# Optimization experiments

Hardware: AMD Instinct MI355X
Metric: run time of the kernel (lower is better)

Reference implementation:

```python
import jax, jax.numpy as jnp
from jax import lax

D_MODEL = 1024
BATCH = 8
SEQ = 2048
DEPTH = 4
DEC_BATCH = 128
DEC_SEQ = 8
PAST_LEN = 8192

N_HEADS = 8
HEAD_DIM = 64
N_KV_HEADS = 2
GROUP = N_HEADS // N_KV_HEADS
ATTN_DIM = N_HEADS * HEAD_DIM
KV_DIM = N_KV_HEADS * HEAD_DIM
WINDOW = 128
Q_BLOCK = 128
CONV_DIM = D_MODEL // 4
CONV_K = 31
POOL_DIM = D_MODEL // 4
POOL_WINDOWS = (2, 4, 8, 16)
N_POOL_GROUPS = 4
POOL_GROUP_DIM = POOL_DIM // N_POOL_GROUPS
POOL_MAX = 16
IN_DIM = ATTN_DIM + 2 * KV_DIM + 2 * CONV_DIM + POOL_DIM
MIX_DIM = ATTN_DIM + CONV_DIM + POOL_DIM
D_FF = ((8 * D_MODEL // 3 + 127) // 128) * 128
RMS_EPS = 1e-6
LN_EPS = 1e-5
NEG_INF = -1e30


def rms_norm(x, g):
    xf = x.astype(jnp.float32)
    y = xf * lax.rsqrt(jnp.mean(xf * xf, axis=-1, keepdims=True) + RMS_EPS)
    return (y * g.astype(jnp.float32)).astype(x.dtype)


def layer_norm(x, g, b):
    xf = x.astype(jnp.float32)
    mu = jnp.mean(xf, axis=-1, keepdims=True)
    xc = xf - mu
    y = xc * lax.rsqrt(jnp.mean(xc * xc, axis=-1, keepdims=True) + LN_EPS)
    return (y * g.astype(jnp.float32) + b.astype(jnp.float32)).astype(x.dtype)


def swiglu(x, wg, wu, wd):
    return (jax.nn.silu(x @ wg) * (x @ wu)) @ wd


def alibi_slopes():
    return jnp.exp2(-8.0 * jnp.arange(1, N_HEADS + 1, dtype=jnp.float32) / N_HEADS)


def window_attention(q, k_ext, v_ext, sinks, pos0):
    B, T = q.shape[0], q.shape[1]
    bq = T if T <= Q_BLOCK else Q_BLOCK
    nb = T // bq
    span = WINDOW + bq
    kidx = jnp.arange(nb)[:, None] * bq + jnp.arange(span)[None, :]
    kb = k_ext[:, kidx]
    vb = v_ext[:, kidx]
    qb = q.reshape(B, nb, bq, N_KV_HEADS, GROUP, HEAD_DIM)
    scale = HEAD_DIM ** -0.5
    logits = jnp.einsum('bnqkgd,bnskd->bnkgqs', qb.astype(jnp.float32),
                        kb.astype(jnp.float32)) * scale
    t_pos = pos0 + jnp.arange(nb)[:, None] * bq + jnp.arange(bq)[None, :]
    s_pos = pos0 - WINDOW + kidx
    dist = t_pos[:, :, None] - s_pos[:, None, :]
    valid = (dist >= 0) & (dist < WINDOW) & (s_pos[:, None, :] >= 0)
    slopes = alibi_slopes().reshape(N_KV_HEADS, GROUP)
    bias = -slopes[None, :, :, None, None] * dist[:, None, None, :, :].astype(jnp.float32)
    logits = jnp.where(valid[:, None, None], logits + bias, NEG_INF)
    sink = sinks.astype(jnp.float32).reshape(N_KV_HEADS, GROUP)[None, None, :, :, None, None]
    m = jnp.maximum(jnp.max(logits, axis=-1, keepdims=True), sink)
    e = jnp.exp(logits - m)
    p = e / (jnp.sum(e, axis=-1, keepdims=True) + jnp.exp(sink - m))
    out = jnp.einsum('bnkgqs,bnskd->bnqkgd', p.astype(v_ext.dtype), vb)
    return out.reshape(B, T, ATTN_DIM)


def conv_module(g_ext, dw_w, dw_b, ln_g, ln_b, pw_w):
    c = lax.conv_general_dilated(g_ext, dw_w[:, None, :].astype(g_ext.dtype), (1,), 'VALID',
                                 dimension_numbers=('NWC', 'WIO', 'NWC'),
                                 feature_group_count=CONV_DIM) + dw_b
    c = layer_norm(c, ln_g, ln_b)
    return jax.nn.silu(c) @ pw_w


def pool_mixer(p_ext, pos0, pool_w, pool_scale):
    P = POOL_MAX - 1
    B, T = p_ext.shape[0], p_ext.shape[1] - P
    pf = p_ext.astype(jnp.float32)
    csum = jnp.cumsum(jnp.pad(pf, ((0, 0), (1, 0), (0, 0))), axis=1)
    cur = pf[:, P:]
    pos = pos0 + jnp.arange(T)
    diffs = []
    for g, w in enumerate(POOL_WINDOWS):
        sl = slice(g * POOL_GROUP_DIM, (g + 1) * POOL_GROUP_DIM)
        wsum = csum[:, P + 1:P + 1 + T, sl] - csum[:, P + 1 - w:P + 1 - w + T, sl]
        cnt = jnp.minimum(w, pos + 1).astype(jnp.float32)[None, :, None]
        diffs.append(wsum / cnt - cur[:, :, sl])
    d = jnp.stack(diffs, axis=2)
    out = jnp.einsum('btgc,gcd->btgd', d, pool_w.astype(jnp.float32)).reshape(B, T, POOL_DIM)
    return (out * pool_scale.astype(jnp.float32)).astype(p_ext.dtype)


def trunk_layer(x, k_buf, v_buf, conv_buf, pool_buf, pos0,
                norm_g, f1g, f1u, f1d, w_in, sinks, dw_w, dw_b, ln_g, ln_b, pw_w,
                pool_w, pool_scale, w_out, f2g, f2u, f2d):
    B, T = x.shape[0], x.shape[1]
    h = x + 0.5 * rms_norm(swiglu(rms_norm(x, norm_g[0]), f1g, f1u, f1d), norm_g[1])
    u = rms_norm(h, norm_g[2])
    z = u @ w_in
    o = 0
    q = z[..., o:o + ATTN_DIM].reshape(B, T, N_HEADS, HEAD_DIM); o += ATTN_DIM
    k = z[..., o:o + KV_DIM].reshape(B, T, N_KV_HEADS, HEAD_DIM); o += KV_DIM
    v = z[..., o:o + KV_DIM].reshape(B, T, N_KV_HEADS, HEAD_DIM); o += KV_DIM
    ga = z[..., o:o + CONV_DIM]; o += CONV_DIM
    gb = z[..., o:o + CONV_DIM]; o += CONV_DIM
    pu = z[..., o:o + POOL_DIM]
    k_ext = jnp.concatenate([k_buf, k], axis=1)
    v_ext = jnp.concatenate([v_buf, v], axis=1)
    attn = window_attention(q, k_ext, v_ext, sinks, pos0)
    g_ext = jnp.concatenate([conv_buf, ga * jax.nn.sigmoid(gb)], axis=1)
    conv = conv_module(g_ext, dw_w, dw_b, ln_g, ln_b, pw_w)
    p_ext = jnp.concatenate([pool_buf, pu], axis=1)
    pool = pool_mixer(p_ext, pos0, pool_w, pool_scale)
    mix = jnp.concatenate([attn, conv, pool], axis=-1) @ w_out
    h = h + rms_norm(mix, norm_g[3])
    y = h + 0.5 * rms_norm(swiglu(rms_norm(h, norm_g[4]), f2g, f2u, f2d), norm_g[5])
    return (y, k_ext[:, -WINDOW:], v_ext[:, -WINDOW:],
            g_ext[:, -(CONV_K - 1):], p_ext[:, -(POOL_MAX - 1):])


def setup_inputs(seed: int = 0) -> dict:
    key = jax.random.key(seed)
    ks = jax.random.split(key, 24)
    nrm = lambda k, s, sc: jax.random.normal(k, s, jnp.float32) * sc
    return {
        "x_prompt": nrm(ks[0], (BATCH, SEQ, D_MODEL), 1.0),
        "x_sample": nrm(ks[1], (DEC_BATCH, DEC_SEQ, D_MODEL), 1.0),
        "state_attn_k": nrm(ks[2], (DEPTH, DEC_BATCH, WINDOW, N_KV_HEADS, HEAD_DIM), 1.0),
        "state_attn_v": nrm(ks[3], (DEPTH, DEC_BATCH, WINDOW, N_KV_HEADS, HEAD_DIM), 1.0),
        "state_conv": nrm(ks[4], (DEPTH, DEC_BATCH, CONV_K - 1, CONV_DIM), 0.5),
        "state_pool": nrm(ks[5], (DEPTH, DEC_BATCH, POOL_MAX - 1, POOL_DIM), 1.0),
        "norm_g": 1.0 + nrm(ks[6], (DEPTH, 6, D_MODEL), 0.02),
        "ffn1_wg": nrm(ks[7], (DEPTH, D_MODEL, D_FF), D_MODEL ** -0.5),
        "ffn1_wu": nrm(ks[8], (DEPTH, D_MODEL, D_FF), D_MODEL ** -0.5),
        "ffn1_wd": nrm(ks[9], (DEPTH, D_FF, D_MODEL), D_FF ** -0.5),
        "w_in": nrm(ks[10], (DEPTH, D_MODEL, IN_DIM), D_MODEL ** -0.5),
        "attn_sinks": nrm(ks[11], (DEPTH, N_HEADS), 0.5),
        "conv_dw_w": nrm(ks[12], (DEPTH, CONV_K, CONV_DIM), CONV_K ** -0.5),
        "conv_dw_b": nrm(ks[13], (DEPTH, CONV_DIM), 0.02),
        "conv_ln_g": 1.0 + nrm(ks[14], (DEPTH, CONV_DIM), 0.02),
        "conv_ln_b": nrm(ks[15], (DEPTH, CONV_DIM), 0.02),
        "conv_pw_w": nrm(ks[16], (DEPTH, CONV_DIM, CONV_DIM), CONV_DIM ** -0.5),
        "pool_w": nrm(ks[17], (DEPTH, N_POOL_GROUPS, POOL_GROUP_DIM, POOL_GROUP_DIM), POOL_GROUP_DIM ** -0.5),
        "pool_scale": 1.0 + nrm(ks[18], (DEPTH, POOL_DIM), 0.1),
        "w_out": nrm(ks[19], (DEPTH, MIX_DIM, D_MODEL), MIX_DIM ** -0.5),
        "ffn2_wg": nrm(ks[20], (DEPTH, D_MODEL, D_FF), D_MODEL ** -0.5),
        "ffn2_wu": nrm(ks[21], (DEPTH, D_MODEL, D_FF), D_MODEL ** -0.5),
        "ffn2_wd": nrm(ks[22], (DEPTH, D_FF, D_MODEL), D_FF ** -0.5),
    }


def reference(x_prompt, x_sample, state_attn_k, state_attn_v, state_conv, state_pool,
              norm_g, ffn1_wg, ffn1_wu, ffn1_wd, w_in, attn_sinks, conv_dw_w, conv_dw_b,
              conv_ln_g, conv_ln_b, conv_pw_w, pool_w, pool_scale, w_out,
              ffn2_wg, ffn2_wu, ffn2_wd):
    params = (norm_g, ffn1_wg, ffn1_wu, ffn1_wd, w_in, attn_sinks, conv_dw_w, conv_dw_b,
              conv_ln_g, conv_ln_b, conv_pw_w, pool_w, pool_scale, w_out,
              ffn2_wg, ffn2_wu, ffn2_wd)
    dt = x_prompt.dtype
    zk = jnp.zeros((BATCH, WINDOW, N_KV_HEADS, HEAD_DIM), dt)
    zc = jnp.zeros((BATCH, CONV_K - 1, CONV_DIM), dt)
    zp = jnp.zeros((BATCH, POOL_MAX - 1, POOL_DIM), dt)
    hp, hs = x_prompt, x_sample
    kp, vp, cp, pp, ksl, vsl, csl, psl = [], [], [], [], [], [], [], []
    for l in range(DEPTH):
        lp = [p[l] for p in params]
        hp, k1, v1, c1, p1 = trunk_layer(hp, zk, zk, zc, zp, 0, *lp)
        hs, k2, v2, c2, p2 = trunk_layer(hs, state_attn_k[l], state_attn_v[l],
                                         state_conv[l], state_pool[l], PAST_LEN, *lp)
        kp.append(k1); vp.append(v1); cp.append(c1); pp.append(p1)
        ksl.append(k2); vsl.append(v2); csl.append(c2); psl.append(p2)
    return (hp, hs,
            jnp.stack(kp), jnp.stack(vp), jnp.stack(cp), jnp.stack(pp),
            jnp.stack(ksl), jnp.stack(vsl), jnp.stack(csl), jnp.stack(psl))
```

## Files before the change

kernel.hip:

```cpp
#include <hip/hip_runtime.h>
#include <hip/hip_cooperative_groups.h>
#include <cstdio>
#include <cstdint>
namespace cg = cooperative_groups;
#ifndef MK_MULTI_LAUNCH
#define MK_MULTI_LAUNCH 0
#endif
namespace pg8 {
#define PG8_LAS __attribute__((address_space(3)))
typedef unsigned short bf16_t;
typedef short bf16x8 __attribute__((ext_vector_type(8)));
typedef float f32x4 __attribute__((ext_vector_type(4)));
typedef unsigned u32x4 __attribute__((ext_vector_type(4)));
constexpr int BM = 256, BK = 64, HALF = 128, HTB = HALF * BK * 2  , STAGE_BYTES = 8 * HTB, NXCD = 8, WGM = 8;

__host__ __device__ __forceinline__ int lds_byte(int r, int c) { const int st = (r >> 4) * 2 + (c >> 5), rr = r & 15, cc = c & 31, ob = rr * 64 + cc * 2; return st * 1024 + (ob ^ (((ob >> 9) & 1) << 5)); }
__host__ __device__ __forceinline__ void stage_rc(int b, int& R, int& C) { const int st = b / 1024, sb = b % 1024, swz = sb ^ (((sb >> 9) & 1) << 5); R = (st >> 1) * 16 + swz / 64; C = (st & 1) * 32 + (swz % 64) / 2; }
__host__ __device__ __forceinline__ int perm32(int rho) { const int n = rho >> 4, i = rho & 15; return 8 * (i >> 2) + 4 * n + (i & 3); }

struct Unit { int pm, pn, k0, nk, which; };
struct Gemm { const bf16_t* A; const bf16_t* Bt; int M, N, K; };

struct StaticOrder {
    static constexpr bool SPLITK = false;
// ... 278 lines not shown
enum { I_XP = 0, I_XS, I_SK, I_SV, I_SC, I_SP, I_NG, I_F1G, I_F1U, I_F1D, I_WIN, I_SINK, I_DWW, I_DWB, I_LNG, I_LNB, I_PW, I_POOLW, I_PSC, I_WOUT, I_F2G, I_F2U, I_F2D };

__device__ __forceinline__ void transpose_item(const float* __restrict__ W, int N, int k0, int n0, bf16* dst, int ldk, LAS float* scr, int lane) {
    float v[32];
#pragma unroll
    for (int i = 0; i < 32; ++i) { const int kk = 2 * i + (lane >> 5); v[i] = __builtin_nontemporal_load(W + (size_t)(k0 + kk) * N + n0 + (lane & 31)); }
#pragma unroll
    for (int i = 0; i < 32; ++i) { const int kk = 2 * i + (lane >> 5); scr[kk * 33 + (lane & 31)] = v[i]; }
    LDS_WAIT();
    const int c = lane & 7;
#pragma unroll
    for (int j = 0; j < 4; ++j) { const int n = (lane >> 3) + 8 * j; const LAS float* s = scr + (8 * c) * 33 + n;
        u32x4 o; o.x = cvt_pk_bf16(s[0 * 33], s[1 * 33]); o.y = cvt_pk_bf16(s[2 * 33], s[3 * 33]); o.z = cvt_pk_bf16(s[4 * 33], s[5 * 33]); o.w = cvt_pk_bf16(s[6 * 33], s[7 * 33]);
        *(u32x4*)(dst + (size_t)n * ldk + k0 + 8 * c) = o; }
    LDS_WAIT();
}
__device__ __forceinline__ int rowmap_gu(int n, int up) { return (n >> 7) * 256 + up * 128 + (n & 127); }
__device__ __forceinline__ int rowmap_in(int n) {
    if (n < 768 || n >= 1280) return n;
    if (n < 1024) { const int ch = n - 768; return 768 + (ch >> 7) * 256 + (ch & 127); }
    const int ch = n - 1024; return 768 + (ch >> 7) * 256 + 128 + (ch & 127);
}
template <bool HAS_D>
__device__ __forceinline__ void norm_row(const float* R, bf16* UD, float* H, const float* ga, float c, const float* gb, int lane, const bf16* P = nullptr, int nsl = 0) {
    f32x4 h[4];
#pragma unroll
    for (int j = 0; j < 4; ++j) h[j] = *(const f32x4*)(R + j * 256 + lane * 4);
    if (HAS_D) {
        f32x4 d[4]; float ss = 0.f;
#pragma unroll
        for (int j = 0; j < 4; ++j) { if (nsl == 0) d[j] = ld_bf4(UD + j * 256 + lane * 4); else { d[j] = ld_bf4(P + j * 256 + lane * 4); for (int s = 1; s < nsl; ++s) d[j] = d[j] + ld_bf4(P + (size_t)s * (1024 * 1024) + j * 256 + lane * 4); } ss += (d[j].x * d[j].x + d[j].y * d[j].y) + (d[j].z * d[j].z + d[j].w * d[j].w); }
        const float rstd = __builtin_amdgcn_rsqf(wave_sum(ss) * (1.f / DM) + RMS_EPS) * c;
#pragma unroll
        for (int j = 0; j < 4; ++j) { const f32x4 g = *(const f32x4*)(ga + j * 256 + lane * 4); h[j] = h[j] + d[j] * g * rstd; *(f32x4*)(H + j * 256 + lane * 4) = h[j]; }
    }
    if (gb) {
        float ss = 0.f;
#pragma unroll
        for (int j = 0; j < 4; ++j) ss += (h[j].x * h[j].x + h[j].y * h[j].y) + (h[j].z * h[j].z + h[j].w * h[j].w);
        const float rstd = __builtin_amdgcn_rsqf(wave_sum(ss) * (1.f / DM) + RMS_EPS);
#pragma unroll
        for (int j = 0; j < 4; ++j) { const f32x4 g = *(const f32x4*)(gb + j * 256 + lane * 4); st_bf4(UD + j * 256 + lane * 4, h[j] * g * rstd); }
    }
}

template <bool RBF> __device__ __forceinline__ f32x4 ld_res(const void* base, size_t off) { if (RBF) return ld_bf4((const bf16*)base + off); else return *(const f32x4*)((const float*)base + off); }
template <bool WF32> __device__ __forceinline__ void st_res(void* base, size_t off, f32x4 v) { if (WF32) *(f32x4*)((float*)base + off) = v; else st_bf4((bf16*)base + off, v); }
template <int NSL, bool RBF, bool WF32>
__device__ __forceinline__ void norm_phase(const void* Rp, const void* Rs, bf16* U, void* Hout, const bf16* P, const float* ga, float c, const float* gb, int gw, int ngw, int lane) {
    f32x4 gA[4], gB[4];
#pragma unroll
    for (int j = 0; j < 4; ++j) { gA[j] = *(const f32x4*)(ga + j * 256 + lane * 4) * c; gB[j] = gb ? *(const f32x4*)(gb + j * 256 + lane * 4) : (f32x4){0.f, 0.f, 0.f, 0.f}; }
    constexpr int RB = 2;
    const bool xloc = (ngw == 2048);
    const int rstep = xloc ? 256 : ngw, rbase = xloc ? ((gw >> 3) & 7) * 2048 + (gw >> 6) * 8 + (gw & 7) : gw, rend = xloc ? rbase + 2048 : MP;
#pragma unroll 1
    for (int row0 = rbase; row0 < rend; row0 += RB * rstep) {
        f32x4 h[RB][4], d[RB][4];
#pragma unroll
        for (int q = 0; q < RB; ++q) { const int row = row0 + q * rstep; if (row < rend) {
#pragma unroll
            for (int j = 0; j < 4; ++j) { h[q][j] = ld_res<RBF>(Rp, (size_t)row * DM + j * 256 + lane * 4); d[q][j] = ld_bf4(U + (size_t)row * DM + j * 256 + lane * 4); } } }
#pragma unroll
        for (int q = 0; q < RB; ++q) { const int row = row0 + q * rstep; if (row < rend) {
            float ss = 0.f;
#pragma unroll
            for (int j = 0; j < 4; ++j) ss += (d[q][j].x * d[q][j].x + d[q][j].y * d[q][j].y) + (d[q][j].z * d[q][j].z + d[q][j].w * d[q][j].w);
            const float rstd = __builtin_amdgcn_rsqf(wave_sum(ss) * (1.f / DM) + RMS_EPS);
            float s2 = 0.f;
#pragma unroll
            for (int j = 0; j < 4; ++j) { h[q][j] = h[q][j] + d[q][j] * gA[j] * rstd; st_res<WF32>(Hout, (size_t)row * DM + j * 256 + lane * 4, h[q][j]);
                s2 += (h[q][j].x * h[q][j].x + h[q][j].y * h[q][j].y) + (h[q][j].z * h[q][j].z + h[q][j].w * h[q][j].w); }
            if (gb) { const float r2 = __builtin_amdgcn_rsqf(wave_sum(s2) * (1.f / DM) + RMS_EPS);
#pragma unroll
                for (int j = 0; j < 4; ++j) st_bf4(U + (size_t)row * DM + j * 256 + lane * 4, h[q][j] * gB[j] * r2); } } }
    }
#pragma unroll 1
    for (int row = MP + gw; row < MTOK; row += ngw) {
        f32x4 h[4], d[4];
#pragma unroll
        for (int j = 0; j < 4; ++j) { h[j] = ld_res<RBF>(Rs, (size_t)(row - MP) * DM + j * 256 + lane * 4); d[j] = (f32x4){0.f, 0.f, 0.f, 0.f}; }
#pragma unroll
        for (int s = 0; s < NSL; ++s)
#pragma unroll
            for (int j = 0; j < 4; ++j) d[j] = d[j] + ld_bf4(P + (size_t)s * (1024 * 1024) + (size_t)(row - MP) * DM + j * 256 + lane * 4);
        float ss = 0.f;
#pragma unroll
        for (int j = 0; j < 4; ++j) ss += (d[j].x * d[j].x + d[j].y * d[j].y) + (d[j].z * d[j].z + d[j].w * d[j].w);
        const float rstd = __builtin_amdgcn_rsqf(wave_sum(ss) * (1.f / DM) + RMS_EPS);
        float s2 = 0.f;
#pragma unroll
        for (int j = 0; j < 4; ++j) { h[j] = h[j] + d[j] * gA[j] * rstd; st_res<WF32>(Hout, (size_t)row * DM + j * 256 + lane * 4, h[j]); s2 += (h[j].x * h[j].x + h[j].y * h[j].y) + (h[j].z * h[j].z + h[j].w * h[j].w); }
        if (gb) { const float r2 = __builtin_amdgcn_rsqf(wave_sum(s2) * (1.f / DM) + RMS_EPS);
#pragma unroll
            for (int j = 0; j < 4; ++j) st_bf4(U + (size_t)row * DM + j * 256 + lane * 4, h[j] * gB[j] * r2); }
    }
}
__device__ __forceinline__ unsigned hb_mask(int row, int ppu, int G) { const int T = (MTOK / 256) * 4 * ppu; unsigned m = 0u;
#pragma unroll
    for (int j = 0; j < 4; ++j) { const int un = (row >> 8) * 4 + j; const int c0 = ((un * ppu + 1) * G - 1) / T, c1 = (((un + 1) * ppu) * G - 1) / T; m |= (c0 != c1 ? 1u : 0u) << j; }
    return m; }
__device__ __forceinline__ const float* xrow(const Params& p, int row) { return row < MP ? p.in[I_XP] + (size_t)row * DM : p.in[I_XS] + (size_t)(row - MP) * DM; }


__device__ __forceinline__ void state_shift_copy(const Params& p, int l, int tix, int nthr) {
    constexpr int PER = 3840 + 3840 + 1408 + 448;
    for (int idx = tix; idx < NDB * PER; idx += nthr) { const int lb = l * NDB + idx / PER; int r = idx % PER; const float* src; float* dst;
        if (r < 3840) { src = p.in[I_SK] + (size_t)lb * 16384 + 1024 + r * 4; dst = p.out + O_KS + (size_t)lb * 16384 + r * 4; }
        else if (r < 7680) { r -= 3840; src = p.in[I_SV] + (size_t)lb * 16384 + 1024 + r * 4; dst = p.out + O_VS + (size_t)lb * 16384 + r * 4; }
        else if (r < 9088) { r -= 7680; src = p.in[I_SC] + (size_t)lb * 7680 + 2048 + r * 4; dst = p.out + O_CS + (size_t)lb * 7680 + r * 4; }
        else { r -= 9088; src = p.in[I_SP] + (size_t)lb * 3840 + 2048 + r * 4; dst = p.out + O_PS + (size_t)lb * 3840 + r * 4; }
        *(f32x4*)dst = *(const f32x4*)src; }
}

__device__ __forceinline__ void prologue(const Params& p, LAS unsigned char* lds, int gw, int ngw, int wave, int lane) {
    LAS float* scr = (LAS float*)(lds + wave * 16384);
    constexpr int I_FF = 16 * 88, I_WIN_N = 16 * 48, I_WO = 8 * 32, PER_L = 6 * I_FF + I_WIN_N + I_WO;
    for (int it = gw; it < DEPTH * PER_L; it += ngw) {
        const int l = it / PER_L; int r = it % PER_L;
        bf16* wl = (bf16*)(p.ws + WS_W + (size_t)l * W_LAYER);
        if (r < 6 * I_FF) {
            const int which = r / I_FF; r -= which * I_FF;
            const int half = which / 3, kind = which % 3;
            if (kind < 2) { const float* W = p.in[(half ? I_F2G : I_F1G) + kind] + (size_t)l * DM * DFF; const int kb = r / 88, nb = r % 88;
                bf16* dst = (bf16*)((unsigned char*)wl + (half ? W_GU2 : W_GU1)) + (size_t)rowmap_gu(nb * 32, kind) * DM;
                transpose_item(W, DFF, kb * 64, nb * 32, dst, DM, scr, lane); }
            else { const float* W = p.in[half ? I_F2D : I_F1D] + (size_t)l * DM * DFF; const int kb = r / 32, nb = r % 32;
                bf16* dst = (bf16*)((unsigned char*)wl + (half ? W_D2 : W_D1)) + (size_t)(nb * 32) * DFF;
                transpose_item(W, DM, kb * 64, nb * 32, dst, DFF, scr, lane); }
        } else if (r < 6 * I_FF + I_WIN_N) { r -= 6 * I_FF; const float* W = p.in[I_WIN] + (size_t)l * DM * NIN; const int kb = r / 48, nb = r % 48;
            bf16* dst = (bf16*)((unsigned char*)wl + W_IN) + (size_t)rowmap_in(nb * 32) * DM;
            transpose_item(W, NIN, kb * 64, nb * 32, dst, DM, scr, lane);
        } else { r -= 6 * I_FF + I_WIN_N; const float* W = p.in[I_WOUT] + (size_t)l * DM * DM; const int kb = r / 32, nb = r % 32;
            bf16* dst = (bf16*)((unsigned char*)wl + W_OUT) + (size_t)(nb * 32) * DM;
            transpose_item(W, DM, kb * 64, nb * 32, dst, DM, scr, lane); }
    }
    for (int fi0 = gw; fi0 < DEPTH * 1024; fi0 += ngw) {
        const int fi = (fi0 >= 2048) ? (fi0 ^ 512) : fi0;
        const int l = fi >> 10, kb = (fi & 1023) >> 4, n = (fi & 15) * 64 + lane;
        const float* wo = p.in[I_WOUT] + (size_t)l * DM * DM;
        float acc[8];
#pragma unroll
        for (int i = 0; i < 8; ++i) acc[i] = 0.f;
        if (kb < 32) {
            const float* pw = p.in[I_PW] + (size_t)l * 65536 + (size_t)(kb * 8) * 256; const float* wc = wo + (size_t)512 * DM + n;
#pragma unroll 1
            for (int j0 = 0; j0 < 256; j0 += 16) { float wv[16];
#pragma unroll
                for (int jj = 0; jj < 16; ++jj) wv[jj] = wc[(size_t)(j0 + jj) * DM];
#pragma unroll
                for (int jj = 0; jj < 16; ++jj)
#pragma unroll
                    for (int i = 0; i < 8; ++i) acc[i] += pw[i * 256 + j0 + jj] * wv[jj]; }
        } else {
            const int kk = (kb - 32) * 8, gi = kk >> 6, c0 = kk & 63;
            const float* pl = p.in[I_POOLW] + (size_t)l * 16384 + gi * 4096 + c0 * 64; const float* sc = p.in[I_PSC] + l * 256 + gi * 64; const float* wc = wo + (size_t)(768 + gi * 64) * DM + n;
#pragma unroll 1
            for (int d0 = 0; d0 < 64; d0 += 16) { float wv[16];
#pragma unroll
                for (int jj = 0; jj < 16; ++jj) wv[jj] = wc[(size_t)(d0 + jj) * DM] * sc[d0 + jj];
#pragma unroll
                for (int jj = 0; jj < 16; ++jj)
#pragma unroll
                    for (int i = 0; i < 8; ++i) acc[i] += pl[i * 64 + d0 + jj] * wv[jj]; }
        }
        u32x4 o; o.x = cvt_pk_bf16(acc[0], acc[1]); o.y = cvt_pk_bf16(acc[2], acc[3]); o.z = cvt_pk_bf16(acc[4], acc[5]); o.w = cvt_pk_bf16(acc[6], acc[7]);
        *(u32x4*)((bf16*)(p.ws + WS_W + (size_t)l * W_LAYER + W_OUT) + (size_t)n * DM + 512 + kb * 8) = o;
    }
    { float* wp = (float*)(p.ws + WS_WPAD); for (int idx = gw * 64 + lane; idx < DEPTH * 64 * 256; idx += ngw * 64) { const int l = idx >> 14, j = ((idx >> 8) & 63) - 15, c = idx & 255; wp[idx] = (j >= 0 && j <= 30) ? p.in[I_DWW][(size_t)l * 31 * 256 + j * 256 + c] : 0.f; } }
    bf16* U = (bf16*)(p.ws + WS_U);
    {
        f32x4 g0[4];
#pragma unroll
        for (int j = 0; j < 4; ++j) g0[j] = *(const f32x4*)(p.in[I_NG] + j * 256 + lane * 4);
#pragma unroll 1
        for (int row0 = gw; row0 < MTOK; row0 += 2 * ngw) {
            f32x4 h[2][4];
#pragma unroll
            for (int q = 0; q < 2; ++q) { const int row = row0 + q * ngw; if (row < MTOK) { const float* R = xrow(p, row);
#pragma unroll
                for (int j = 0; j < 4; ++j) h[q][j] = *(const f32x4*)(R + j * 256 + lane * 4); } }
#pragma unroll
            for (int q = 0; q < 2; ++q) { const int row = row0 + q * ngw; if (row < MTOK) { float ss = 0.f;
#pragma unroll
                for (int j = 0; j < 4; ++j) ss += (h[q][j].x * h[q][j].x + h[q][j].y * h[q][j].y) + (h[q][j].z * h[q][j].z + h[q][j].w * h[q][j].w);
                const float rstd = __builtin_amdgcn_rsqf(wave_sum(ss) * (1.f / DM) + RMS_EPS);
// ... 87 lines not shown
        }
        const f32x4 bias = *(const f32x4*)(p.in[I_DWB] + l * 256 + ch), lg = *(const f32x4*)(p.in[I_LNG] + l * 256 + ch), lb = *(const f32x4*)(p.in[I_LNB] + l * 256 + ch);
#pragma unroll
        for (int tt = 0; tt < NT; ++tt) { const f32x4 c = acc[tt] + bias; const float mean = wave_sum((c.x + c.y) + (c.z + c.w)) * (1.f / 256.f); const f32x4 d = c - mean;
            const float var = wave_sum((d.x * d.x + d.y * d.y) + (d.z * d.z + d.w * d.w)) * (1.f / 256.f); const float rstd = __builtin_amdgcn_rsqf(var + LN_EPS);
            f32x4 y = d * rstd * lg + lb; y.x *= pg8::sigmoidf_fast(y.x); y.y *= pg8::sigmoidf_fast(y.y); y.z *= pg8::sigmoidf_fast(y.z); y.w *= pg8::sigmoidf_fast(y.w);
            st_bf4(MIX + (size_t)(row0 + tt) * DM + 512 + ch, y); }
    }
    {
        const int wsz = 2 << (lane >> 4);
        const float f4 = wsz >= 4 ? 1.f : 0.f, f8 = wsz >= 8 ? 1.f : 0.f, f16 = wsz >= 16 ? 1.f : 0.f;
        const float* sp = p.in[I_SP] + (size_t)(l * NDB + b) * 15 * 256 + ch;
        const bf16* zp = Z + (size_t)(SAMP ? MP + b * DSEQ : b * SEQ) * ZLD + 1024 + ch;
        constexpr int NROW = 15 + NT, NRB = (NROW + 7) / 8 * 8;
        f32x4 acc[NT];
#pragma unroll
        for (int tt = 0; tt < NT; ++tt) acc[tt] = zero4;
#pragma unroll
        for (int r0 = 0; r0 < NRB; r0 += 8) {
            f32x4 val[8];
#pragma unroll
            for (int i = 0; i < 8; ++i) { const int r = r0 + i;
                if (SAMP) { const int rs = r < 14 ? r : 14, rz = r < 15 ? 0 : (r > 22 ? 7 : r - 15); if (r < 15) val[i] = *(const f32x4*)(sp + rs * 256); else val[i] = ld_bf4(zp + (size_t)rz * ZLD); }
                else { const int t = t0 + r - 15, tc = t < 0 ? 0 : (t > SEQ - 1 ? SEQ - 1 : t); const f32x4 z = ld_bf4(zp + (size_t)tc * ZLD); val[i] = t >= 0 ? z : zero4; } }
#pragma unroll
            for (int i = 0; i < 8; ++i)
#pragma unroll
                for (int tt = 0; tt < NT; ++tt) { const int ii = 15 + tt - (r0 + i);
                    if (ii == 0) { const int pos = SAMP ? 8192 + tt : t0 + tt; const int cnt = wsz < pos + 1 ? wsz : pos + 1; acc[tt] += val[i] * (1.f - (float)cnt); }
                    else if (ii == 1) acc[tt] += val[i];
                    else if (ii >= 2 && ii < 4) acc[tt] += val[i] * f4;
                    else if (ii >= 4 && ii < 8) acc[tt] += val[i] * f8;
                    else if (ii >= 8 && ii < 16) acc[tt] += val[i] * f16; }
#pragma unroll
            for (int i = 0; i < 8; ++i) { const int r = r0 + i; if (r >= 15 && r < NROW) { const int tok = r - 15;
                if (SAMP) *(f32x4*)(p.out + O_PS + ((size_t)(l * NDB + b) * 15 + 7 + tok) * 256 + ch) = val[i];
                else if (t0 + tok >= SEQ - 15) *(f32x4*)(p.out + O_PP + ((size_t)(l * NB + b) * 15 + (t0 + tok - (SEQ - 15))) * 256 + ch) = val[i]; } }
            asm volatile("" ::: "memory");
        }
#pragma unroll
        for (int tt = 0; tt < NT; ++tt) { const int pos = SAMP ? 8192 + tt : t0 + tt; const int cnt = wsz < pos + 1 ? wsz : pos + 1; const float ic = 1.0f / (float)cnt;
            st_bf4(MIX + (size_t)(row0 + tt) * DM + 768 + ch, acc[tt] * ic); }
    }
}

__device__ __forceinline__ void mixer_phase(const Params& p, LAS unsigned char* lds, int l, int gw, int ngw, int wave, int lane, int tid) {
    const bf16* Z = (const bf16*)(p.ws + WS_Z); bf16* MIX = (bf16*)(p.ws + WS_MIX);
    LAS bf16* Ks = (LAS bf16*)lds; LAS bf16* Vt = (LAS bf16*)(lds + VT_OFF);
    const int fr = lane & 15, fq = lane >> 4;
    const float* sinks = p.in[I_SINK] + l * 8;
    for (int uid = blockIdx.x; uid < 256 + NDB; uid += gridDim.x) {
        __syncthreads();
        if (uid < 256) {
            const int pu = (gridDim.x == 256) ? ((uid & 7) * 32 + (uid >> 3)) : uid;
            const int b = pu >> 5, qb = (pu >> 1) & 15, kv = pu & 1;
            u32x4 k4s[4], v4s[4];
#pragma unroll
            for (int it = 0; it < 4; ++it) { const int c = tid + it * 512, j = c >> 3, dc = (c & 7) * 8, t = qb * 128 - 128 + j;
                k4s[it] = (u32x4){0u, 0u, 0u, 0u}; v4s[it] = k4s[it];
                if (t >= 0) { const bf16* zr = Z + (size_t)(b * SEQ + t) * ZLD; k4s[it] = *(const u32x4*)(zr + 512 + kv * 64 + dc); v4s[it] = *(const u32x4*)(zr + 640 + kv * 64 + dc); } }
#pragma unroll
            for (int it = 0; it < 4; ++it) { const int c = tid + it * 512, j = c >> 3, dc = (c & 7) * 8; const u32x4 k4 = k4s[it], v4 = v4s[it];
                *(LAS u32x4*)(Ks + j * KSTR + dc) = k4;
                const unsigned vv[4] = {v4.x, v4.y, v4.z, v4.w};
#pragma unroll
                for (int e = 0; e < 4; ++e) { Vt[(dc + 2 * e) * VSTR + j] = (bf16)(vv[e] & 0xffffu); Vt[(dc + 2 * e + 1) * VSTR + j] = (bf16)(vv[e] >> 16); }
                if (qb == 15 && j >= 128) { const size_t o = ((size_t)(l * NB + b) * 128 + (j - 128)) * 128 + kv * 64 + dc; float* ko = p.out + O_KP + o; float* vo = p.out + O_VP + o;
                    const unsigned kk[4] = {k4.x, k4.y, k4.z, k4.w};
                    *(f32x4*)ko = (f32x4){__uint_as_float(kk[0] << 16), __uint_as_float(kk[0] & 0xffff0000u), __uint_as_float(kk[1] << 16), __uint_as_float(kk[1] & 0xffff0000u)};
                    *(f32x4*)(ko + 4) = (f32x4){__uint_as_float(kk[2] << 16), __uint_as_float(kk[2] & 0xffff0000u), __uint_as_float(kk[3] << 16), __uint_as_float(kk[3] & 0xffff0000u)};
                    *(f32x4*)vo = (f32x4){__uint_as_float(vv[0] << 16), __uint_as_float(vv[0] & 0xffff0000u), __uint_as_float(vv[1] << 16), __uint_as_float(vv[1] & 0xffff0000u)};
                    *(f32x4*)(vo + 4) = (f32x4){__uint_as_float(vv[2] << 16), __uint_as_float(vv[2] & 0xffff0000u), __uint_as_float(vv[3] << 16), __uint_as_float(vv[3] & 0xffff0000u)}; }
            }
            __syncthreads();
            const int g = wave >> 1, h = kv * 4 + g; const float slope = __builtin_amdgcn_exp2f(-(float)(h + 1)), sink = sinks[h];
            const bf16* qp0 = Z + ((size_t)b * SEQ + qb * 128 + (wave & 1) * 64 + fr) * ZLD + h * 64 + fq * 8;
            bf16x8 q0 = *(const bf16x8*)qp0, q1 = *(const bf16x8*)(qp0 + 32);
#pragma unroll 1
            for (int qq = 0; qq < 4; ++qq) { const int qi = (wave & 1) * 64 + qq * 16 + fr; const size_t row = (size_t)b * SEQ + qb * 128 + qi;
                const bf16* qn = qp0 + (size_t)((qq + 1) & 3) * 16 * ZLD; const bf16x8 n0 = *(const bf16x8*)qn, n1 = *(const bf16x8*)(qn + 32);
                const int j0 = (((wave & 1) * 4 + qq) & ~1) * 16;
                attn_wave<10>(Ks + j0 * KSTR, Vt + j0, q0, q1, qi, j0, qb == 0 ? qi + 1 : 128, slope, sink, MIX + row * DM + h * 64, fr, fq); q0 = n0; q1 = n1; }
        } else {
            const int b = uid - 256;
            for (int c = tid; c < 160 * 16; c += 512) { const int j = c >> 4, kvh = (c >> 3) & 1, dc = (c & 7) * 8;
                u32x4 k4 = (u32x4){0u, 0u, 0u, 0u}, v4 = k4;
                if (j < 128) { const size_t o = ((size_t)(l * NDB + b) * 128 + j) * 128 + kvh * 64 + dc; const float* ks = p.in[I_SK] + o; const float* vs = p.in[I_SV] + o;
                    const f32x4 a0 = *(const f32x4*)ks, a1 = *(const f32x4*)(ks + 4), b0 = *(const f32x4*)vs, b1 = *(const f32x4*)(vs + 4);
                    k4.x = cvt_pk_bf16(a0.x, a0.y); k4.y = cvt_pk_bf16(a0.z, a0.w); k4.z = cvt_pk_bf16(a1.x, a1.y); k4.w = cvt_pk_bf16(a1.z, a1.w);
                    v4.x = cvt_pk_bf16(b0.x, b0.y); v4.y = cvt_pk_bf16(b0.z, b0.w); v4.z = cvt_pk_bf16(b1.x, b1.y); v4.w = cvt_pk_bf16(b1.z, b1.w); }
                else if (j < 136) { const bf16* zr = Z + (size_t)(MP + b * DSEQ + (j - 128)) * ZLD; k4 = *(const u32x4*)(zr + 512 + kvh * 64 + dc); v4 = *(const u32x4*)(zr + 640 + kvh * 64 + dc);
                    const size_t o = ((size_t)(l * NDB + b) * 128 + 120 + (j - 128)) * 128 + kvh * 64 + dc; float* ko = p.out + O_KS + o; float* vo = p.out + O_VS + o;
                    const unsigned kk[4] = {k4.x, k4.y, k4.z, k4.w}, vv2[4] = {v4.x, v4.y, v4.z, v4.w};
                    *(f32x4*)ko = (f32x4){__uint_as_float(kk[0] << 16), __uint_as_float(kk[0] & 0xffff0000u), __uint_as_float(kk[1] << 16), __uint_as_float(kk[1] & 0xffff0000u)};
                    *(f32x4*)(ko + 4) = (f32x4){__uint_as_float(kk[2] << 16), __uint_as_float(kk[2] & 0xffff0000u), __uint_as_float(kk[3] << 16), __uint_as_float(kk[3] & 0xffff0000u)};
                    *(f32x4*)vo = (f32x4){__uint_as_float(vv2[0] << 16), __uint_as_float(vv2[0] & 0xffff0000u), __uint_as_float(vv2[1] << 16), __uint_as_float(vv2[1] & 0xffff0000u)};
                    *(f32x4*)(vo + 4) = (f32x4){__uint_as_float(vv2[2] << 16), __uint_as_float(vv2[2] & 0xffff0000u), __uint_as_float(vv2[3] << 16), __uint_as_float(vv2[3] & 0xffff0000u)}; }
                *(LAS u32x4*)(Ks + kvh * KTILE + j * KSTR + dc) = k4;
                const unsigned vv[4] = {v4.x, v4.y, v4.z, v4.w};
#pragma unroll
                for (int e = 0; e < 4; ++e) { Vt[kvh * VTILE + (dc + 2 * e) * VSTR + j] = (bf16)(vv[e] & 0xffffu); Vt[kvh * VTILE + (dc + 2 * e + 1) * VSTR + j] = (bf16)(vv[e] >> 16); }
            }
            __syncthreads();
            if (wave < 4) { const int kvh = wave >> 1, rr = (wave & 1) * 16 + fr, qi = rr & 7, h = kvh * 4 + (rr >> 3);
                const float slope = __builtin_amdgcn_exp2f(-(float)(h + 1)), sink = sinks[h]; const size_t row = (size_t)MP + b * DSEQ + qi;
                const bf16* qp = Z + row * ZLD + h * 64;
                attn_wave<10>(Ks + kvh * KTILE, Vt + kvh * VTILE, *(const bf16x8*)(qp + fq * 8), *(const bf16x8*)(qp + 32 + fq * 8), qi, 0, 128, slope, sink, MIX + row * DM + h * 64, fr, fq); }
        }
    }
    if (ngw == 2048) {
        if (blockIdx.x >= 128) { const int unit = ((int)blockIdx.x & 7) * 128 + (((int)blockIdx.x - 128) >> 3) * 8 + wave;     convpool_unit<false, 16>(p, Z, MIX, l, unit * 16, unit >> 7, (unit & 127) * 16, lane); }
        else if (wave == 4) { const int sb = (int)blockIdx.x; convpool_unit<true, 8>(p, Z, MIX, l, MP + sb * 8, sb, 0, lane); }
    } else {
        for (int unit = gw; unit < MP / 16 + NDB; unit += ngw) {
            if (unit < MP / 16) convpool_unit<false, 16>(p, Z, MIX, l, unit * 16, unit >> 7, (unit & 127) * 16, lane);
            else convpool_unit<true, 8>(p, Z, MIX, l, MP + (unit - MP / 16) * 8, unit - MP / 16, 0, lane);
        }
    }
}

#define XB_TMO      128
#define XB_XCNT(j)  (256  + 64 * (j))
#define XB_XSUB(j)  (1280 + 64 * (j))
#define XB_XGEN(j)  (2304 + 64 * (j))
#define XB_TOP      3328
#define XB_TOPGEN   3392
#define XCD_BAR_WORDS 3456
#define XB_SPIN_CAP (1u << 18)
__device__ __forceinline__ unsigned xb_ld(unsigned* p)              { return __hip_atomic_load(p, __ATOMIC_RELAXED, __HIP_MEMORY_SCOPE_AGENT); }
__device__ __forceinline__ unsigned xb_add(unsigned* p, unsigned v) { return __hip_atomic_fetch_add(p, v, __ATOMIC_RELAXED, __HIP_MEMORY_SCOPE_AGENT); }
__device__ __forceinline__ unsigned xb_xcc_id() { return (unsigned)__builtin_amdgcn_s_getreg((3 << 11) | 20) & 0xFu; }
#define XB_SPIN(cond, bar) do { unsigned _sp = 0; while (cond) { __builtin_amdgcn_s_sleep(1); \
    if ((++_sp & 255u) == 0u) { if (xb_ld(&(bar)[XB_TMO])) break; if (_sp > XB_SPIN_CAP) { atomicAdd(&(bar)[XB_TMO], 1u); break; } } } } while (0)
struct XcdBarrier { unsigned* bar; unsigned x; volatile LAS unsigned* st; };
__device__ __forceinline__ XcdBarrier xcd_barrier_post(unsigned* bar, volatile LAS unsigned* st) {
    XcdBarrier b; b.bar = bar; b.x = xb_xcc_id(); b.st = st;
    if (threadIdx.x == 0) (void)xb_add(&bar[XB_XCNT(b.x)], 1u);
    return b;
}
__device__ __forceinline__ void xcd_barrier_complete(unsigned* bar, unsigned x, unsigned& nloc, unsigned& nx) {
    const unsigned G = gridDim.x * gridDim.y * gridDim.z;
    unsigned sum, cnt, mine, sp = 0u;
    for (;;) {
        sum = 0u; cnt = 0u; mine = 0u;
#pragma unroll
        for (unsigned j = 0; j < 16; ++j) { const unsigned c = xb_ld(&bar[XB_XCNT(j)]); sum += c; cnt += (c > 0u) ? 1u : 0u; mine = (j == x) ? c : mine; }
        if (sum == G) break;
        __builtin_amdgcn_s_sleep(1);
        if ((++sp & 255u) == 0u) { if (xb_ld(&bar[XB_TMO])) break; if (sp > XB_SPIN_CAP) { atomicAdd(&bar[XB_TMO], 1u); break; } }
    }
    nloc = mine > 0u ? mine : 1u; nx = cnt > 0u ? cnt : 1u;
}
__device__ __forceinline__ void xcd_barrier(const XcdBarrier& b) {
    asm volatile("s_waitcnt vmcnt(0)" ::: "memory");
    __syncthreads();
    if (threadIdx.x == 0) {
        unsigned* bar = b.bar;
        __builtin_amdgcn_s_waitcnt(0);
        unsigned nloc = b.st[0], nx = b.st[1];
        if (nloc == 0u) { xcd_barrier_complete(bar, b.x, nloc, nx); b.st[0] = nloc; b.st[1] = nx; }
        const unsigned old = xb_add(&bar[XB_XSUB(b.x)], 1u);
        const unsigned gen = old / nloc;
        if (old + 1u == (gen + 1u) * nloc) {
            __builtin_amdgcn_fence(__ATOMIC_RELEASE, "agent");
            asm volatile("s_waitcnt vmcnt(0)" ::: "memory");
            const unsigned og = xb_add(&bar[XB_TOP], 1u);
            const unsigned tg = og / nx;
            if (og + 1u == (tg + 1u) * nx) xb_add(&bar[XB_TOPGEN], 1u);
            else XB_SPIN(xb_ld(&bar[XB_TOPGEN]) == tg, bar);
            __builtin_amdgcn_fence(__ATOMIC_ACQUIRE, "agent");
            xb_add(&bar[XB_XGEN(b.x)], 1u);
            asm volatile("s_waitcnt vmcnt(0)" ::: "memory");
        } else {
            XB_SPIN(xb_ld(&bar[XB_XGEN(b.x)]) == gen, bar);
            __builtin_amdgcn_fence(__ATOMIC_ACQUIRE, "agent");
            asm volatile("s_waitcnt vmcnt(0)" ::: "memory");
        }
    }
    __syncthreads();
}

__global__ void __launch_bounds__(512, 2) mega_fwd(Params p) {
    extern __shared__ __attribute__((aligned(16))) unsigned char lds_raw[];
    LAS unsigned char* lds = (LAS unsigned char*)lds_raw;
    cg::grid_group grid = cg::this_grid();
    const int lo = p.ph_lo, hi = p.ph_hi;
    const int ngw = gridDim.x * 8;
    unsigned* barw = (unsigned*)p.ws;
    volatile LAS unsigned* bst = (volatile LAS unsigned*)(lds + LDS_BYTES - 16);
    if (threadIdx.x == 0) { bst[0] = 0u; bst[1] = 0u; }
    __syncthreads();
    XcdBarrier xbar = xcd_barrier_post(barw, bst);
    if (hi == -12345) grid.sync();
    const float one = p.one;
#define FRESH() int tid_ = threadIdx.x; asm volatile("" : "+v"(tid_)); const int lane = tid_ & 63, wave = __builtin_amdgcn_readfirstlane(tid_ >> 6), gw = blockIdx.x * 8 + wave
#define IN(k) (lo <= (k) && (k) < hi)
#define SEAM(k) do { if (lo <= (k) && (k) + 1 < hi) { xcd_barrier(xbar); if (MK_DUP & 64) xcd_barrier(xbar); } } while (0)
    bf16* U = (bf16*)(p.ws + WS_U); bf16* ACT = (bf16*)(p.ws + WS_ACT); bf16* Zb = (bf16*)(p.ws + WS_Z); bf16* MIX = (bf16*)(p.ws + WS_MIX);
    float* H = p.out; const bf16* D1b = (const bf16*)(p.ws + WS_D1); bf16* Hb = (bf16*)(p.ws + WS_HB);
    const int vcu = (gridDim.x % 8 == 0) ? (int)(blockIdx.x % 8) * (int)(gridDim.x / 8) + (int)(blockIdx.x / 8) : (int)blockIdx.x;
    if (IN(0)) REP(1) { FRESH(); prologue(p, lds, gw, ngw, wave, lane); }
    SEAM(0);
#pragma unroll 1
    for (int l = 0; l < DEPTH; ++l) {
        const int pb = 1 + 10 * l;
        const unsigned char* wl = p.ws + WS_W + (size_t)l * W_LAYER;
        const float* ng = p.in[I_NG] + (size_t)l * 6 * DM;
#pragma unroll 1
        for (int half = 0; half < 2; ++half) {
            const int hb = pb + (half ? 7 : 0);
            if (IN(hb)) REP(2) {
                pg8::Gemm g{U, (const bf16*)(wl + (half ? W_GU2 : W_GU1)), MTOK, NGU, DM}; pg8::StaticOrder S; S.init(MTOK, NGU, gridDim.x, blockIdx.x);
                pg8::EpiSwiGLU E{ACT, DFF};
                pg8::gemm_phase<pg8::EpiSwiGLU, pg8::StaticOrder, true, true>(lds, g, S, E);
            }
            SEAM(hb);
            if (IN(hb + 1)) REP(4) {
                pg8::Gemm g{ACT, (const bf16*)(wl + (half ? W_D2 : W_D1)), MTOK, DM, DFF}; pg8::HybridOrder S; S.init(DFF, gridDim.x, blockIdx.x);
                pg8::EpiPlain E{U, DM, one, (WS_D1 - WS_U) / 2};
                pg8::gemm_phase<pg8::EpiPlain, pg8::HybridOrder, true, true>(lds, g, S, E);
            }
            SEAM(hb + 1);
            if (IN(hb + 2)) {
                FRESH();
                const float* ga = ng + (half ? 5 : 1) * DM; const float* gb = half ? (l + 1 < DEPTH ? ng + 6 * DM : nullptr) : ng + 2 * DM;
                if (l == 0 && half == 0) norm_phase<16, false, false>(p.in[I_XP], p.in[I_XS], U, Hb, D1b, ga, 0.5f, gb, gw, ngw, lane);
                else if (l == DEPTH - 1 && half == 1) norm_phase<16, true, true>(Hb, Hb + (size_t)MP * DM, U, H, D1b, ga, 0.5f, gb, gw, ngw, lane);
                else norm_phase<16, true, false>(Hb, Hb + (size_t)MP * DM, U, Hb, D1b, ga, 0.5f, gb, gw, ngw, lane);
            }
            SEAM(hb + 2);
            if (half == 0) {
                if (IN(pb + 3)) REP(8) {
                    pg8::Gemm g{U, (const bf16*)(wl + W_IN), MTOK, NIN, DM}; pg8::StaticOrder S; S.init(MTOK, NIN, gridDim.x, blockIdx.x);
                    pg8::EpiZ E{Zb, ZLD, one};
                    pg8::gemm_phase<pg8::EpiZ, pg8::StaticOrder, true, true>(lds, g, S, E);
                    { constexpr int NU = (MTOK / 256) * (NIN / 256); const int nfull = NU % (int)gridDim.x;
                      FRESH(); if (rep_ == 0) { if (nfull > 0 && (int)blockIdx.x >= nfull) state_shift_copy(p, l, ((int)blockIdx.x - nfull) * 512 + tid_, ((int)gridDim.x - nfull) * 512); else if (nfull == 0) state_shift_copy(p, l, (int)blockIdx.x * 512 + tid_, (int)gridDim.x * 512); } (void)lane; (void)wave; (void)gw; }
                }
                SEAM(pb + 3);
                if (IN(pb + 4)) REP(16) { FRESH(); mixer_phase(p, lds, l, gw, ngw, wave, lane, tid_); }
                SEAM(pb + 4);
                if (IN(pb + 5)) REP(32) {
                    pg8::Gemm g{MIX, (const bf16*)(wl + W_OUT), MTOK, DM, DM}; pg8::HybridOrder S; S.init(DM, gridDim.x, blockIdx.x);
                    pg8::EpiPlain E{U, DM, one, (WS_D1 - WS_U) / 2};
                    pg8::gemm_phase<pg8::EpiPlain, pg8::HybridOrder, true, true>(lds, g, S, E);
                }
                SEAM(pb + 5);
                if (IN(pb + 6)) {
                    FRESH();
                    norm_phase<8, true, false>(Hb, Hb + (size_t)MP * DM, U, Hb, D1b, ng + 3 * DM, 1.0f, ng + 4 * DM, gw, ngw, lane);
                }
                SEAM(pb + 6);
            }
        }
    }
#undef IN
#undef SEAM
#undef FRESH
}

extern "C" void kernel_launch(void* const* d_in, const int* in_sizes, int n_in, void* d_out, int out_size, void* d_ws, size_t ws_size, hipStream_t stream) {
    static int grid = 0;
    if (grid == 0) {
        if (n_in != 23 || (size_t)out_size != O_END || ws_size < WS_END) { fprintf(stderr, "kernel_launch: unexpected shapes: n_in %d out %d ws %zu\n", n_in, out_size, ws_size); grid = -1; return; }
        int dev = 0, cus = 0, per_cu = 0;
        hipGetDevice(&dev); hipDeviceGetAttribute(&cus, hipDeviceAttributeMultiprocessorCount, dev);
        if (hipFuncSetAttribute((const void*)mega_fwd, hipFuncAttributeMaxDynamicSharedMemorySize, LDS_BYTES) != hipSuccess) { fprintf(stderr, "kernel_launch: hipFuncSetAttribute failed\n"); grid = -1; return; }
        if (hipOccupancyMaxActiveBlocksPerMultiprocessor(&per_cu, (const void*)mega_fwd, 512, LDS_BYTES) != hipSuccess || per_cu < 1) { fprintf(stderr, "kernel_launch: occupancy query says %d\n", per_cu); per_cu = 1; }
        (void)hipGetLastError();
        grid = cus * 1;
        if (grid != 256) { fprintf(stderr, "kernel_launch: built for a 256-CU device (hybrid split-K order); got %d\n", grid); grid = -1; return; }
        fprintf(stderr, "kernel_launch: grid %d (cus %d, per_cu %d)\n", grid, cus, per_cu);
    }
    if (grid < 0) return;
    if (hipMemsetAsync(d_ws, 0, 16384, stream) != hipSuccess) { fprintf(stderr, "kernel_launch: memset of the barrier words failed\n"); return; }
    Params a{};
    for (int i = 0; i < 23; ++i) a.in[i] = (const float*)d_in[i];
    a.out = (float*)d_out; a.ws = (unsigned char*)d_ws; a.one = 1.0f;
#if MK_MULTI_LAUNCH
    for (int k = 0; k < NPH; ++k) { a.ph_lo = k; a.ph_hi = k + 1; hipLaunchKernelGGL(mega_fwd, dim3(grid), dim3(512), LDS_BYTES, stream, a); }
#else
    a.ph_lo = 0; a.ph_hi = NPH;
    void* args[] = {&a};
    hipError_t e = hipLaunchCooperativeKernel((const void*)mega_fwd, dim3(grid), dim3(512), args, LDS_BYTES, stream);
    if (e != hipSuccess) fprintf(stderr, "kernel_launch: cooperative launch failed: %s (grid %d)\n", hipGetErrorString(e), grid);
#endif
}
```

Before: 3.303 ms.

## Defer FFN2 weight conversion into idle tail blocks of earlier GEMM phases

The prologue now converts and transposes only the FFN1 weights, W_in and W_out. The FFN2 down-projection weights are converted by blocks left idle at the tail of the layer's first gate/up GEMM, and the FFN2 gate/up weights by idle tail blocks of the W_in GEMM. This shortens the serial prologue by hiding weight conversion in otherwise idle slots. The change also removes the XCD-local row and unit remapping in the norm phase, the attention unit assignment and the conv/pool unit assignment, reverting them to plain linear indexing, which may change cache locality.

```diff
diff --git a/kernel.hip b/kernel.hip
--- a/kernel.hip
+++ b/kernel.hip
@@ -354,17 +354,15 @@
 #pragma unroll
     for (int j = 0; j < 4; ++j) { gA[j] = *(const f32x4*)(ga + j * 256 + lane * 4) * c; gB[j] = gb ? *(const f32x4*)(gb + j * 256 + lane * 4) : (f32x4){0.f, 0.f, 0.f, 0.f}; }
     constexpr int RB = 2;
-    const bool xloc = (ngw == 2048);
-    const int rstep = xloc ? 256 : ngw, rbase = xloc ? ((gw >> 3) & 7) * 2048 + (gw >> 6) * 8 + (gw & 7) : gw, rend = xloc ? rbase + 2048 : MP;
 #pragma unroll 1
-    for (int row0 = rbase; row0 < rend; row0 += RB * rstep) {
+    for (int row0 = gw; row0 < MP; row0 += RB * ngw) {
         f32x4 h[RB][4], d[RB][4];
 #pragma unroll
-        for (int q = 0; q < RB; ++q) { const int row = row0 + q * rstep; if (row < rend) {
+        for (int q = 0; q < RB; ++q) { const int row = row0 + q * ngw; if (row < MP) {
 #pragma unroll
             for (int j = 0; j < 4; ++j) { h[q][j] = ld_res<RBF>(Rp, (size_t)row * DM + j * 256 + lane * 4); d[q][j] = ld_bf4(U + (size_t)row * DM + j * 256 + lane * 4); } } }
 #pragma unroll
-        for (int q = 0; q < RB; ++q) { const int row = row0 + q * rstep; if (row < rend) {
+        for (int q = 0; q < RB; ++q) { const int row = row0 + q * ngw; if (row < MP) {
             float ss = 0.f;
 #pragma unroll
             for (int j = 0; j < 4; ++j) ss += (d[q][j].x * d[q][j].x + d[q][j].y * d[q][j].y) + (d[q][j].z * d[q][j].z + d[q][j].w * d[q][j].w);
@@ -415,13 +413,26 @@
         *(f32x4*)dst = *(const f32x4*)src; }
 }
 
+__device__ __forceinline__ void convert_ffn2(const Params& p, LAS unsigned char* lds, int l, int part, int wix, int nw, int wave, int lane) {
+    LAS float* scr = (LAS float*)(lds + wave * 16384);
+    unsigned char* wl = p.ws + WS_W + (size_t)l * W_LAYER;
+    if (part == 0) {
+        const float* W = p.in[I_F2D] + (size_t)l * DM * DFF;
+        for (int r = wix; r < 44 * 32; r += nw) { const int kb = r / 32, nb = r % 32; transpose_item(W, DM, kb * 64, nb * 32, (bf16*)(wl + W_D2) + (size_t)(nb * 32) * DFF, DFF, scr, lane); }
+    } else {
+        for (int r0 = wix; r0 < 2 * 16 * 88; r0 += nw) { const int kind = r0 / (16 * 88), r = r0 % (16 * 88), kb = r / 88, nb = r % 88;
+            const float* W = p.in[I_F2G + kind] + (size_t)l * DM * DFF;
+            transpose_item(W, DFF, kb * 64, nb * 32, (bf16*)(wl + W_GU2) + (size_t)rowmap_gu(nb * 32, kind) * DM, DM, scr, lane); }
+    }
+}
+
 __device__ __forceinline__ void prologue(const Params& p, LAS unsigned char* lds, int gw, int ngw, int wave, int lane) {
     LAS float* scr = (LAS float*)(lds + wave * 16384);
-    constexpr int I_FF = 16 * 88, I_WIN_N = 16 * 48, I_WO = 8 * 32, PER_L = 6 * I_FF + I_WIN_N + I_WO;
+    constexpr int I_FF = 16 * 88, I_WIN_N = 16 * 48, I_WO = 8 * 32, NFF = 3, PER_L = NFF * I_FF + I_WIN_N + I_WO;
     for (int it = gw; it < DEPTH * PER_L; it += ngw) {
         const int l = it / PER_L; int r = it % PER_L;
         bf16* wl = (bf16*)(p.ws + WS_W + (size_t)l * W_LAYER);
-        if (r < 6 * I_FF) {
+        if (r < NFF * I_FF) {
             const int which = r / I_FF; r -= which * I_FF;
             const int half = which / 3, kind = which % 3;
             if (kind < 2) { const float* W = p.in[(half ? I_F2G : I_F1G) + kind] + (size_t)l * DM * DFF; const int kb = r / 88, nb = r % 88;
@@ -430,10 +441,10 @@
             else { const float* W = p.in[half ? I_F2D : I_F1D] + (size_t)l * DM * DFF; const int kb = r / 32, nb = r % 32;
                 bf16* dst = (bf16*)((unsigned char*)wl + (half ? W_D2 : W_D1)) + (size_t)(nb * 32) * DFF;
                 transpose_item(W, DM, kb * 64, nb * 32, dst, DFF, scr, lane); }
-        } else if (r < 6 * I_FF + I_WIN_N) { r -= 6 * I_FF; const float* W = p.in[I_WIN] + (size_t)l * DM * NIN; const int kb = r / 48, nb = r % 48;
+        } else if (r < NFF * I_FF + I_WIN_N) { r -= NFF * I_FF; const float* W = p.in[I_WIN] + (size_t)l * DM * NIN; const int kb = r / 48, nb = r % 48;
             bf16* dst = (bf16*)((unsigned char*)wl + W_IN) + (size_t)rowmap_in(nb * 32) * DM;
             transpose_item(W, NIN, kb * 64, nb * 32, dst, DM, scr, lane);
-        } else { r -= 6 * I_FF + I_WIN_N; const float* W = p.in[I_WOUT] + (size_t)l * DM * DM; const int kb = r / 32, nb = r % 32;
+        } else { r -= NFF * I_FF + I_WIN_N; const float* W = p.in[I_WOUT] + (size_t)l * DM * DM; const int kb = r / 32, nb = r % 32;
             bf16* dst = (bf16*)((unsigned char*)wl + W_OUT) + (size_t)(nb * 32) * DM;
             transpose_item(W, DM, kb * 64, nb * 32, dst, DM, scr, lane); }
     }
@@ -627,8 +638,7 @@
     for (int uid = blockIdx.x; uid < 256 + NDB; uid += gridDim.x) {
         __syncthreads();
         if (uid < 256) {
-            const int pu = (gridDim.x == 256) ? ((uid & 7) * 32 + (uid >> 3)) : uid;
-            const int b = pu >> 5, qb = (pu >> 1) & 15, kv = pu & 1;
+            const int b = uid >> 5, qb = (uid >> 1) & 15, kv = uid & 1;
             u32x4 k4s[4], v4s[4];
 #pragma unroll
             for (int it = 0; it < 4; ++it) { const int c = tid + it * 512, j = c >> 3, dc = (c & 7) * 8, t = qb * 128 - 128 + j;
@@ -684,7 +694,7 @@
         }
     }
     if (ngw == 2048) {
-        if (blockIdx.x >= 128) { const int unit = ((int)blockIdx.x & 7) * 128 + (((int)blockIdx.x - 128) >> 3) * 8 + wave;     convpool_unit<false, 16>(p, Z, MIX, l, unit * 16, unit >> 7, (unit & 127) * 16, lane); }
+        if (blockIdx.x >= 128) { const int unit = ((int)blockIdx.x - 128) * 8 + wave; convpool_unit<false, 16>(p, Z, MIX, l, unit * 16, unit >> 7, (unit & 127) * 16, lane); }
         else if (wave == 4) { const int sb = (int)blockIdx.x; convpool_unit<true, 8>(p, Z, MIX, l, MP + sb * 8, sb, 0, lane); }
     } else {
         for (int unit = gw; unit < MP / 16 + NDB; unit += ngw) {
@@ -788,6 +798,8 @@
                 pg8::Gemm g{U, (const bf16*)(wl + (half ? W_GU2 : W_GU1)), MTOK, NGU, DM}; pg8::StaticOrder S; S.init(MTOK, NGU, gridDim.x, blockIdx.x);
                 pg8::EpiSwiGLU E{ACT, DFF};
                 pg8::gemm_phase<pg8::EpiSwiGLU, pg8::StaticOrder, true, true>(lds, g, S, E);
+                if (half == 0) { constexpr int NU1 = (MTOK / 256) * (NGU / 256); const int nfull = NU1 % (int)gridDim.x;
+                    FRESH(); if (rep_ == 0) { if (nfull > 0 && (int)blockIdx.x >= nfull) convert_ffn2(p, lds, l, 0, ((int)blockIdx.x - nfull) * 8 + wave, ((int)gridDim.x - nfull) * 8, wave, lane); else if (nfull == 0) convert_ffn2(p, lds, l, 0, gw, ngw, wave, lane); } }
             }
             SEAM(hb);
             if (IN(hb + 1)) REP(4) {
@@ -810,7 +822,7 @@
                     pg8::EpiZ E{Zb, ZLD, one};
                     pg8::gemm_phase<pg8::EpiZ, pg8::StaticOrder, true, true>(lds, g, S, E);
                     { constexpr int NU = (MTOK / 256) * (NIN / 256); const int nfull = NU % (int)gridDim.x;
-                      FRESH(); if (rep_ == 0) { if (nfull > 0 && (int)blockIdx.x >= nfull) state_shift_copy(p, l, ((int)blockIdx.x - nfull) * 512 + tid_, ((int)gridDim.x - nfull) * 512); else if (nfull == 0) state_shift_copy(p, l, (int)blockIdx.x * 512 + tid_, (int)gridDim.x * 512); } (void)lane; (void)wave; (void)gw; }
+                      FRESH(); if (rep_ == 0) { if (nfull > 0 && (int)blockIdx.x >= nfull) { state_shift_copy(p, l, ((int)blockIdx.x - nfull) * 512 + tid_, ((int)gridDim.x - nfull) * 512); convert_ffn2(p, lds, l, 1, ((int)blockIdx.x - nfull) * 8 + wave, ((int)gridDim.x - nfull) * 8, wave, lane); } else if (nfull == 0) { state_shift_copy(p, l, (int)blockIdx.x * 512 + tid_, (int)gridDim.x * 512); convert_ffn2(p, lds, l, 1, gw, ngw, wave, lane); } } }
                 }
                 SEAM(pb + 3);
                 if (IN(pb + 4)) REP(16) { FRESH(); mixer_phase(p, lds, l, gw, ngw, wave, lane, tid_); }
```

New measurement: 3.261 ms. About the same (-1.3%).
